# Performance work log

Hardware: AMD Instinct MI355X
Metric: run time of the kernel (lower is better)

Reference implementation:

```python
import math
import jax, jax.numpy as jnp
from jax import lax

D_MODEL = 1024
BATCH = 16
SEQ = 2048
DEPTH = 2
DEC_BATCH = 8
DEC_SEQ = 2048

HY_WIDTH = D_MODEL // 2
HY_ORDER = 2
FILT_EMB = 33
FILT_BANDS = (FILT_EMB - 1) // 2
FILT_HIDDEN = 64
DECAY_TARGET = 1e-2
FAST_DECAY_PCT = 0.3
SLOW_DECAY_PCT = 1.5
N_DIR = 2
HEAD_DIM = 64
N_Q_HEADS = (D_MODEL // 2) // HEAD_DIM
N_KV_HEADS = 2
GQA_GROUP = N_Q_HEADS // N_KV_HEADS
WINDOW = 128
BLOCK = 128
ROPE_THETA = 10000.0
ATTN_WIDTH = N_Q_HEADS * HEAD_DIM
KV_WIDTH = N_KV_HEADS * HEAD_DIM
HY_COLS = (HY_ORDER + 1) * HY_WIDTH
IN_COLS = HY_COLS + ATTN_WIDTH + 2 * KV_WIDTH + 2 * D_MODEL
SPLITS = (HY_COLS, HY_COLS + ATTN_WIDTH, HY_COLS + ATTN_WIDTH + KV_WIDTH,
          HY_COLS + ATTN_WIDTH + 2 * KV_WIDTH, HY_COLS + ATTN_WIDTH + 2 * KV_WIDTH + D_MODEL)
PEER_HEADS = 8
N_KEYS = 128
N_EXPERTS = N_KEYS * N_KEYS
PEER_TOPK = 16
PEER_QDIM = 256
PEER_HALF = PEER_QDIM // 2
PEER_CHUNK = 128
EPS = 1e-6


def rmsnorm(x, gain):
    x32 = x.astype(jnp.float32)
    y = x32 * lax.rsqrt(jnp.mean(x32 * x32, axis=-1, keepdims=True) + EPS)
    return y.astype(x.dtype) * gain


def rope(x):
    L = x.shape[1]
    inv = ROPE_THETA ** (-jnp.arange(0, HEAD_DIM, 2, dtype=jnp.float32) / HEAD_DIM)
    ang = jnp.arange(L, dtype=jnp.float32)[:, None] * inv[None, :]
    cos = jnp.cos(ang)[None, :, None, :]
    sin = jnp.sin(ang)[None, :, None, :]
    x32 = x.astype(jnp.float32)
    x1, x2 = x32[..., :HEAD_DIM // 2], x32[..., HEAD_DIM // 2:]
    return jnp.concatenate([x1 * cos - x2 * sin, x2 * cos + x1 * sin], axis=-1).astype(x.dtype)


def implicit_filters(L, w1, b1, freq, w2, b2, w3):
    f32 = jnp.float32
    t = jnp.linspace(0.0, 1.0, L, dtype=f32)[:, None]
    w = 2.0 * math.pi * jnp.arange(L, dtype=f32)[:, None] / L
    bands = jnp.linspace(1e-4, FILT_BANDS - 1, FILT_BANDS, dtype=f32)[None, :]
    z = jnp.concatenate([t, jnp.cos(bands * w), -jnp.sin(bands * w)], axis=-1)
    fr = freq.astype(f32)
    a = jnp.sin(fr * (z @ w1.astype(f32) + b1.astype(f32)))
    a = jnp.sin(fr * (a @ w2.astype(f32) + b2.astype(f32)))
    hf = (a @ w3.astype(f32)).reshape(L, HY_ORDER, N_DIR, HY_WIDTH)
    max_decay = math.log(DECAY_TARGET) / FAST_DECAY_PCT
    min_decay = math.log(DECAY_TARGET) / SLOW_DECAY_PCT
    deltas = jnp.linspace(min_decay, max_decay, HY_WIDTH, dtype=f32)
    hf = hf * jnp.exp(-t * jnp.abs(deltas))[:, None, None, :]
    h_full = jnp.concatenate([hf[:, :, 0], jnp.zeros((1, HY_ORDER, HY_WIDTH), f32), hf[:0:-1, :, 1]], axis=0)
    return jnp.fft.rfft(h_full, axis=0)


def fftconv(u, Hf, bias):
    L = u.shape[1]
    u32 = u.astype(jnp.float32)
    U = jnp.fft.rfft(u32, n=2 * L, axis=1)
    y = jnp.fft.irfft(U * Hf[None], n=2 * L, axis=1)[:, :L]
    return (y + u32 * bias.astype(jnp.float32)).astype(u.dtype)


def window_attention(q, k, v, sink):
    B, L = q.shape[0], q.shape[1]
    nb = L // BLOCK
    qb = q.reshape(B, nb, BLOCK, N_KV_HEADS, GQA_GROUP, HEAD_DIM)
    pad = ((0, 0), (BLOCK, BLOCK), (0, 0), (0, 0))
    kp = jnp.pad(k, pad).reshape(B, nb + 2, BLOCK, N_KV_HEADS, HEAD_DIM)
    vp = jnp.pad(v, pad).reshape(B, nb + 2, BLOCK, N_KV_HEADS, HEAD_DIM)
    kb = jnp.concatenate([kp[:, :-2], kp[:, 1:-1], kp[:, 2:]], axis=2)
    vb = jnp.concatenate([vp[:, :-2], vp[:, 1:-1], vp[:, 2:]], axis=2)
    s = jnp.einsum('bnqkgd,bnjkd->bnkgqj', qb, kb).astype(jnp.float32) * (HEAD_DIM ** -0.5)
    blk = jnp.arange(nb)[:, None, None] * BLOCK
    qpos = blk + jnp.arange(BLOCK)[None, :, None]
    kpos = blk - BLOCK + jnp.arange(3 * BLOCK)[None, None, :]
    valid = (jnp.abs(kpos - qpos) <= WINDOW) & (kpos >= 0) & (kpos < L)
    s = jnp.where(valid[None, :, None, None], s, -jnp.inf)
    sk = sink.astype(jnp.float32).reshape(N_KV_HEADS, GQA_GROUP)[None, None, :, :, None, None]
    m = jnp.maximum(jnp.max(s, axis=-1, keepdims=True), sk)
    p = jnp.exp(s - m)
    p = p / (jnp.sum(p, axis=-1, keepdims=True) + jnp.exp(sk - m))
    o = jnp.einsum('bnkgqj,bnjkd->bnqkgd', p.astype(v.dtype), vb)
    return o.reshape(B, L, ATTN_WIDTH)


def token_mixer(h, w_in, conv_w, conv_b, f_w1, f_b1, f_freq, f_w2, f_b2, f_w3, f_bias,
                q_gain, k_gain, sink, w_pa, w_pb, w_out):
    B, L, _ = h.shape
    z = h @ w_in
    hy, q, k, v, ga, gb = jnp.split(z, SPLITS, axis=-1)
    hp = jnp.pad(hy, ((0, 0), (1, 1), (0, 0)))
    hy = hp[:, :-2] * conv_w[0] + hp[:, 1:-1] * conv_w[1] + hp[:, 2:] * conv_w[2] + conv_b
    v0, x1, x2 = jnp.split(hy, HY_ORDER + 1, axis=-1)
    Hf = implicit_filters(L, f_w1, f_b1, f_freq, f_w2, f_b2, f_w3)
    zz = x1 * fftconv(v0, Hf[:, 0], f_bias[0])
    ya = x2 * fftconv(zz, Hf[:, 1], f_bias[1])
    q = rope(rmsnorm(q.reshape(B, L, N_Q_HEADS, HEAD_DIM), q_gain))
    k = rope(rmsnorm(k.reshape(B, L, N_KV_HEADS, HEAD_DIM), k_gain))
    v = v.reshape(B, L, N_KV_HEADS, HEAD_DIM)
    yb = window_attention(q, k, v, sink)
    merged = jax.nn.sigmoid(ga) * (ya @ w_pa) + jax.nn.sigmoid(gb) * (yb @ w_pb)
    return merged @ w_out


def peer(h, wq, k1, k2, u_tab, v_tab):
    B, L, D = h.shape
    T = B * L
    ht = h.reshape(T, D)
    q = (ht @ wq).reshape(T, PEER_HEADS, PEER_QDIM)
    s1 = jnp.einsum('thd,nd->thn', q[..., :PEER_HALF], k1).astype(jnp.float32)
    s2 = jnp.einsum('thd,nd->thn', q[..., PEER_HALF:], k2).astype(jnp.float32)
    v1, i1 = lax.top_k(s1, PEER_TOPK)
    v2, i2 = lax.top_k(s2, PEER_TOPK)
    cand = (v1[..., :, None] + v2[..., None, :]).reshape(T, PEER_HEADS, PEER_TOPK * PEER_TOPK)
    vs, ic = lax.top_k(cand, PEER_TOPK)
    e1 = jnp.take_along_axis(i1, ic // PEER_TOPK, axis=-1)
    e2 = jnp.take_along_axis(i2, ic % PEER_TOPK, axis=-1)
    idx = e1 * N_KEYS + e2
    g = jax.nn.softmax(vs, axis=-1).astype(h.dtype)
    nc = T // PEER_CHUNK

    def chunk(args):
        xc, ec, gc = args
        a = jnp.einsum('td,thkd->thk', xc, u_tab[ec])
        w = gc * jax.nn.gelu(a, approximate=False)
        return jnp.einsum('thk,thkd->td', w, v_tab[ec])

    y = lax.map(chunk, (ht.reshape(nc, PEER_CHUNK, D),
                        idx.reshape(nc, PEER_CHUNK, PEER_HEADS, PEER_TOPK),
                        g.reshape(nc, PEER_CHUNK, PEER_HEADS, PEER_TOPK)))
    return y.reshape(B, L, D)


def trunk(x, c, w_mod, b_mod, g_norm1, g_norm2, w_in, conv_w, conv_b, f_w1, f_b1, f_freq, f_w2, f_b2, f_w3,
          f_bias, q_gain, k_gain, sink, w_pa, w_pb, w_out, peer_wq, peer_k1, peer_k2, peer_u, peer_v):
    for l in range(DEPTH):
        mod = jax.nn.silu(c) @ w_mod[l] + b_mod[l]
        sh1, sc1, gt1, sh2, sc2, gt2 = [m[:, None, :] for m in jnp.split(mod, 6, axis=-1)]
        h = rmsnorm(x, g_norm1[l]) * (1.0 + sc1) + sh1
        x = x + gt1 * token_mixer(h, w_in[l], conv_w[l], conv_b[l], f_w1[l], f_b1[l], f_freq[l], f_w2[l],
                                  f_b2[l], f_w3[l], f_bias[l], q_gain[l], k_gain[l], sink[l],
                                  w_pa[l], w_pb[l], w_out[l])
        h = rmsnorm(x, g_norm2[l]) * (1.0 + sc2) + sh2
        x = x + gt2 * peer(h, peer_wq[l], peer_k1[l], peer_k2[l], peer_u[l], peer_v[l])
    return x


def setup_inputs(seed: int = 0) -> dict:
    key = jax.random.key(seed)
    ks = iter(jax.random.split(key, 32))
    f32 = jnp.float32

    def nrm(shape, scale):
        return jax.random.normal(next(ks), shape, f32) * scale

    def gain(shape):
        return 1.0 + nrm(shape, 0.02)

    D = D_MODEL
    return {
        'x_prompt': nrm((BATCH, SEQ, D), 1.0),
        'x_sample': nrm((DEC_BATCH, DEC_SEQ, D), 1.0),
        'c_prompt': nrm((BATCH, D), 1.0),
        'c_sample': nrm((DEC_BATCH, D), 1.0),
        'w_mod': nrm((DEPTH, D, 6 * D), 0.5 * D ** -0.5),
        'b_mod': nrm((DEPTH, 6 * D), 0.02),
        'g_norm1': gain((DEPTH, D)),
        'g_norm2': gain((DEPTH, D)),
        'w_in': nrm((DEPTH, D, IN_COLS), D ** -0.5),
        'conv_w': nrm((DEPTH, 3, HY_COLS), 3 ** -0.5),
        'conv_b': nrm((DEPTH, HY_COLS), 0.02),
        'f_w1': nrm((DEPTH, FILT_EMB, FILT_HIDDEN), FILT_EMB ** -0.5),
        'f_b1': nrm((DEPTH, FILT_HIDDEN), 0.02),
        'f_freq': gain((DEPTH, FILT_HIDDEN)),
        'f_w2': nrm((DEPTH, FILT_HIDDEN, FILT_HIDDEN), FILT_HIDDEN ** -0.5),
        'f_b2': nrm((DEPTH, FILT_HIDDEN), 0.02),
        'f_w3': nrm((DEPTH, FILT_HIDDEN, HY_ORDER * N_DIR * HY_WIDTH), 0.02),
        'f_bias': nrm((DEPTH, HY_ORDER, HY_WIDTH), 0.5),
        'q_gain': gain((DEPTH, HEAD_DIM)),
        'k_gain': gain((DEPTH, HEAD_DIM)),
        'sink': nrm((DEPTH, N_Q_HEADS), 0.5),
        'w_pa': nrm((DEPTH, HY_WIDTH, D), HY_WIDTH ** -0.5),
        'w_pb': nrm((DEPTH, ATTN_WIDTH, D), ATTN_WIDTH ** -0.5),
        'w_out': nrm((DEPTH, D, D), D ** -0.5),
        'peer_wq': nrm((DEPTH, D, PEER_HEADS * PEER_QDIM), D ** -0.5),
        'peer_k1': nrm((DEPTH, N_KEYS, PEER_HALF), PEER_HALF ** -0.5),
        'peer_k2': nrm((DEPTH, N_KEYS, PEER_HALF), PEER_HALF ** -0.5),
        'peer_u': nrm((DEPTH, N_EXPERTS, D), D ** -0.5),
        'peer_v': nrm((DEPTH, N_EXPERTS, D), PEER_HEADS ** -0.5),
    }


def reference(x_prompt, x_sample, c_prompt, c_sample, w_mod, b_mod, g_norm1, g_norm2, w_in, conv_w, conv_b,
              f_w1, f_b1, f_freq, f_w2, f_b2, f_w3, f_bias, q_gain, k_gain, sink, w_pa, w_pb, w_out,
              peer_wq, peer_k1, peer_k2, peer_u, peer_v):
    y_prompt = trunk(x_prompt, c_prompt, w_mod, b_mod, g_norm1, g_norm2, w_in, conv_w, conv_b, f_w1, f_b1,
                     f_freq, f_w2, f_b2, f_w3, f_bias, q_gain, k_gain, sink, w_pa, w_pb, w_out,
                     peer_wq, peer_k1, peer_k2, peer_u, peer_v)
    y_sample = trunk(x_sample, c_sample, w_mod, b_mod, g_norm1, g_norm2, w_in, conv_w, conv_b, f_w1, f_b1,
                     f_freq, f_w2, f_b2, f_w3, f_bias, q_gain, k_gain, sink, w_pa, w_pb, w_out,
                     peer_wq, peer_k1, peer_k2, peer_u, peer_v)
    return (y_prompt, y_sample)
```

## Files before the change

### kernel.hip

```cpp
#include <hip/hip_runtime.h>
#include <hip/hip_bf16.h>
#include <hip/hip_cooperative_groups.h>
#include <cstdio>
#include <cstdint>
namespace cg = cooperative_groups;

typedef unsigned short bf16_t;
using bf16x8 = __attribute__((ext_vector_type(8))) short;
using f32x16 = __attribute__((ext_vector_type(16))) float;

constexpr int DM = 1024;
constexpr int NB = 24;
constexpr int SEQ = 2048;
constexpr int NTOK = NB * SEQ;
constexpr int NBP = 16;
constexpr int INC = 4352;
constexpr int HYC = 1536;
constexpr int HYW = 512;
constexpr int QKVC = 768;
constexpr int TM = 192;
constexpr int NTILE = NTOK / TM;
constexpr int NTHR = 512;
constexpr int NEXP = 16384;
constexpr int SMEM_BYTES = 155648;
// ... 55 lines not shown
__device__ __forceinline__ void glds16(const bf16_t* g, char* l) {
  __builtin_amdgcn_global_load_lds((const __attribute__((address_space(1))) void*)g, (__attribute__((address_space(3))) void*)l, 16, 0, 0);
}
template <int NT>
__device__ __forceinline__ void gemm_core2(const bf16_t* __restrict__ A, int lda, const bf16_t* __restrict__ B, int ldb,
                                           int K, char* lds, f32x16 (&acc)[3][NT]) {
  constexpr int BROWS = 128 * NT;
  constexpr int STAGE = (192 + BROWS) * 128;
  const int tid = otid();
  const int lane = tid & 63, w = tid >> 6;
  const int wm = w >> 2, wn = w & 3;
#pragma unroll
  for (int i = 0; i < 3; ++i)
#pragma unroll
    for (int n = 0; n < NT; ++n)
#pragma unroll
      for (int j = 0; j < 16; ++j) acc[i][n][j] = 0.f;
  const int lr = lane >> 3, lc = lane & 7;
  const bf16_t* pa[3];
  const bf16_t* pb[2 * NT];
#pragma unroll
  for (int i = 0; i < 3; ++i) {
    const int row = (w + 8 * i) * 8 + lr;
    pa[i] = A + (size_t)row * lda + ((lc ^ ((row >> 1) & 7)) * 8);
  }
#pragma unroll
  for (int i = 0; i < 2 * NT; ++i) {
    const int row = (w + 8 * i) * 8 + lr;
    pb[i] = B + (size_t)row * ldb + ((lc ^ ((row >> 1) & 7)) * 8);
  }
  const int nk = K >> 6;
  lds_barrier();
  {
#pragma unroll
    for (int i = 0; i < 3; ++i) glds16(pa[i], lds + (w + 8 * i) * 1024);
#pragma unroll
    for (int i = 0; i < 2 * NT; ++i) glds16(pb[i], lds + 192 * 128 + (w + 8 * i) * 1024);
  }
  asm volatile("s_waitcnt vmcnt(0)" ::: "memory");
  __syncthreads();
  const int fr = lane & 31, hh = lane >> 5;
  int aoff[3], akey[3], boff[NT], bkey[NT];
#pragma unroll
  for (int mi = 0; mi < 3; ++mi) { const int r = wm * 96 + mi * 32 + fr; aoff[mi] = r * 128; akey[mi] = (r >> 1) & 7; }
#pragma unroll
  for (int ni = 0; ni < NT; ++ni) { const int r = wn * 32 * NT + ni * 32 + fr; boff[ni] = 192 * 128 + r * 128; bkey[ni] = (r >> 1) & 7; }
#pragma unroll 1
  for (int kt = 0; kt < nk; ++kt) {
    if (kt + 1 < nk) {
      char* sb = lds + ((kt + 1) & 1) * STAGE;
      const int ko = (kt + 1) << 6;
#pragma unroll
      for (int i = 0; i < 3; ++i) glds16(pa[i] + ko, sb + (w + 8 * i) * 1024);
#pragma unroll
      for (int i = 0; i < 2 * NT; ++i) glds16(pb[i] + ko, sb + 192 * 128 + (w + 8 * i) * 1024);
    }
    const char* st = lds + (kt & 1) * STAGE;
    bf16x8 afr[2][3], bfr[2][NT];
#pragma unroll
    for (int ni = 0; ni < NT; ++ni) bfr[0][ni] = *(const bf16x8*)(st + boff[ni] + ((hh ^ bkey[ni]) << 4));
#pragma unroll
    for (int mi = 0; mi < 3; ++mi) afr[0][mi] = *(const bf16x8*)(st + aoff[mi] + ((hh ^ akey[mi]) << 4));
#pragma unroll
    for (int kk = 0; kk < 4; ++kk) {
      const int cur = kk & 1, nxt = cur ^ 1;
      if (kk < 3) {
        const int kc = 2 * (kk + 1) + hh;
#pragma unroll
        for (int ni = 0; ni < NT; ++ni) bfr[nxt][ni] = *(const bf16x8*)(st + boff[ni] + ((kc ^ bkey[ni]) << 4));
#pragma unroll
        for (int mi = 0; mi < 3; ++mi) afr[nxt][mi] = *(const bf16x8*)(st + aoff[mi] + ((kc ^ akey[mi]) << 4));
      }
      __builtin_amdgcn_sched_barrier(0);
#pragma unroll
      for (int mi = 0; mi < 3; ++mi)
#pragma unroll
        for (int ni = 0; ni < NT; ++ni) acc[mi][ni] = __builtin_amdgcn_mfma_f32_32x32x16_bf16(afr[cur][mi], bfr[cur][ni], acc[mi][ni], 0, 0, 0);
      __builtin_amdgcn_sched_barrier(0);
    }
    asm volatile("s_waitcnt vmcnt(0)" ::: "memory");
    __syncthreads();
  }
}
#define ACC_ROW(wm, mi, reg, lane) ((wm) * 96 + (mi) * 32 + ((reg) & 3) + 8 * ((reg) >> 2) + 4 * ((lane) >> 5))

template <int NT>
__device__ __forceinline__ void acc_to_lds(const f32x16 (&acc)[3][NT], float* ct, int LD, int half) {
  const int tid_ = otid(); const int lane = tid_ & 63, w = tid_ >> 6, wm = w >> 2, wn = w & 3;
  if (NT == 2 && (wn >> 1) != half) return;
#pragma unroll
  for (int ni = 0; ni < NT; ++ni) {
    const int n = (NT == 2 ? (wn & 1) * 64 : wn * 32) + ni * 32 + (lane & 31);
#pragma unroll
    for (int mi = 0; mi < 3; ++mi)
#pragma unroll
      for (int r = 0; r < 16; ++r) ct[ACC_ROW(wm, mi, r, lane) * LD + n] = acc[mi][ni][r];
  }
}
constexpr int LDT = 196;
template <int NT>
__device__ __forceinline__ void acc_to_lds_T(const f32x16 (&acc)[3][NT], float* ctT, int half) {
  const int tid_ = otid(); const int lane = tid_ & 63, w = tid_ >> 6, wm = w >> 2, wn = w & 3;
  if (NT == 2 && (wn >> 1) != half) return;
#pragma unroll
  for (int ni = 0; ni < NT; ++ni) {
    const int n = (NT == 2 ? (wn & 1) * 64 : wn * 32) + ni * 32 + (lane & 31);
#pragma unroll
    for (int mi = 0; mi < 3; ++mi)
#pragma unroll
      for (int g4 = 0; g4 < 4; ++g4) {
        const int r0 = wm * 96 + mi * 32 + 8 * g4 + 4 * (lane >> 5);
        float4 v; v.x = acc[mi][ni][g4 * 4 + 0]; v.y = acc[mi][ni][g4 * 4 + 1]; v.z = acc[mi][ni][g4 * 4 + 2]; v.w = acc[mi][ni][g4 * 4 + 3];
        *(float4*)(ctT + n * LDT + r0) = v;
      }
  }
}
__device__ __forceinline__ void store_tile_bf16(const float* ct, bf16_t* dst, int ldd, int tok0, int n0) {
#pragma unroll 1
  for (int it = otid(); it < 192 * 16; it += NTHR) {
    const int c8 = it & 15, r = it >> 4;
    const float4 a = *(const float4*)(ct + r * 132 + c8 * 8), b = *(const float4*)(ct + r * 132 + c8 * 8 + 4);
    uint4 o; o.x = pack2(a.x, a.y); o.y = pack2(a.z, a.w); o.z = pack2(b.x, b.y); o.w = pack2(b.z, b.w);
    *(uint4*)(dst + (size_t)(tok0 + r) * ldd + n0 + c8 * 8) = o;
  }
}

__device__ void p0_transpose_tile(const float* __restrict__ src, bf16_t* __restrict__ dst, int R, int C, int tr, int tc, char* smem) {
  float* t = (float*)smem;
  const int tid = otid();
  __syncthreads();
#pragma unroll
  for (int i = 0; i < 8; ++i) {
    int r = (tid >> 6) + 8 * i, c = tid & 63;
    t[r * 65 + c] = src[(size_t)(tr * 64 + r) * C + tc * 64 + c];
  }
  __syncthreads();
#pragma unroll
  for (int i = 0; i < 8; ++i) {
    int cc = (tid >> 6) + 8 * i, rr = tid & 63;
    dst[(size_t)(tc * 64 + cc) * R + tr * 64 + rr] = f2bf(t[rr * 65 + cc]);
  }
}

__device__ void p0_wc_item(const Params& p, int l, int ph, int kt, char* smem) {
  float* wqs = (float*)smem;
  float* ks = wqs + 64 * 129;
  const int tid = otid();
  const float* wq = p.peer_wq + (size_t)l * DM * 2048;
  const float* kk = ((ph & 1) ? p.peer_k2 : p.peer_k1) + (size_t)l * 128 * 128;
  __syncthreads();
  for (int e = tid; e < 64 * 128; e += NTHR) {
    int r = e >> 7, d = e & 127;
    wqs[r * 129 + d] = wq[(size_t)(kt * 64 + r) * 2048 + ph * 128 + d];
  }
  for (int e = tid; e < 128 * 128; e += NTHR) {
    int r = e >> 7, d = e & 127;
    ks[r * 129 + d] = kk[r * 128 + d];
  }
  __syncthreads();
  const int key = tid & 127, k0 = (tid >> 7) * 16;
  float acc[16];
#pragma unroll
  for (int i = 0; i < 16; ++i) acc[i] = 0.f;
  for (int d = 0; d < 128; ++d) {
    float kv = ks[key * 129 + d];
#pragma unroll
// ... 163 lines not shown
  __syncthreads();
  for (int e = tid; e < 2048; e += NTHR) {
    int bi = e >> 10, j = e & 1023;
    int b = b0 + bi; if (b > NB - 1) b = NB - 1;
    const float* m = p.mod + ((size_t)l * NB + b) * 6144 + which * 3072;
    scl[e] = g[j] * (1.f + m[1024 + j]);
    shf[e] = m[j];
  }
  __syncthreads();
  for (int r = w; r < TM; r += 8) {
    const int tok = tok0 + r;
    const int bi = (tok >> 11) - b0;
    const float* xr = from_inputs ? xrow_in(p, tok) : (p.out + (size_t)tok * DM);
    float4 v[4];
    float ss = 0.f;
#pragma unroll
    for (int i = 0; i < 4; ++i) {
      v[i] = *(const float4*)(xr + lane * 4 + 256 * i);
      ss += v[i].x * v[i].x + v[i].y * v[i].y + v[i].z * v[i].z + v[i].w * v[i].w;
    }
    ss = wave_sum(ss);
    const float rs = rsqrtf(ss * (1.f / DM) + 1e-6f);
#pragma unroll
    for (int i = 0; i < 4; ++i) {
      const int j = lane * 4 + 256 * i;
      const float4 sc4 = *(const float4*)(scl + bi * 1024 + j);
      const float4 sh4 = *(const float4*)(shf + bi * 1024 + j);
      uint2 o;
      o.x = pack2(v[i].x * rs * sc4.x + sh4.x, v[i].y * rs * sc4.y + sh4.y);
      o.y = pack2(v[i].z * rs * sc4.z + sh4.z, v[i].w * rs * sc4.w + sh4.w);
      *(uint2*)(p.hbuf + (size_t)tok * DM + j) = o;
    }
  }
  __syncthreads();
}

__device__ void phase_c(const Params& p, int tile, int l, bool from_inputs, char* smem) {
  norm_rows(p, tile, l, 0, from_inputs, smem);
  const int tid = otid();
  const int tok0 = tile * TM;
  const bf16_t* A = p.hbuf + (size_t)tok0 * DM;
  const bf16_t* W = p.WinT + (size_t)l * INC * DM;
  float* ct = (float*)smem;
  f32x16 acc[3][2];
#pragma unroll 1
  for (int nt = 0; nt < 9; ++nt) {
    gemm_core2<2>(A, DM, W + (size_t)nt * 256 * DM, DM, DM, smem, acc);
#pragma unroll 1
    for (int half = 0; half < 2; ++half) {
      const int nc = nt * 2 + half;
      if (nc < 12) {
        acc_to_lds_T<2>(acc, ct, half);
        lds_barrier();
#pragma unroll 1
        for (int it = tid; it < 128 * 24; it += NTHR) {
          const int tg = it % 24, nl = it / 24;
          const float4 a = *(const float4*)(ct + nl * LDT + tg * 8), b4 = *(const float4*)(ct + nl * LDT + tg * 8 + 4);
          uint4 o; o.x = pack2(a.x, a.y); o.y = pack2(a.z, a.w); o.z = pack2(b4.x, b4.y); o.w = pack2(b4.z, b4.w);
          const int tok = tok0 + tg * 8;
          const int b = tok >> 11, sq = tok & 2047;
          *(uint4*)(p.zT + ((size_t)b * HYC + nc * 128 + nl) * SEQ + sq) = o;
        }
      } else {
        acc_to_lds<2>(acc, ct, 132, half);
        lds_barrier();
        store_tile_bf16(ct, p.zqkv, QKVC, tok0, nc * 128 - HYC);
      }
      lds_barrier();
    }
  }
}

__device__ __forceinline__ void load_conv8(const bf16_t* __restrict__ zrow, int s0, float w0, float w1, float w2, float cb, float (&o)[8]) {
  uint4 v = *(const uint4*)(zrow + s0);
  float z[10];
  z[0] = (s0 > 0) ? bf2f(zrow[s0 - 1]) : 0.f;
  z[1] = lo2f(v.x); z[2] = hi2f(v.x); z[3] = lo2f(v.y); z[4] = hi2f(v.y);
  z[5] = lo2f(v.z); z[6] = hi2f(v.z); z[7] = lo2f(v.w); z[8] = hi2f(v.w);
  z[9] = (s0 + 8 < SEQ) ? bf2f(zrow[s0 + 8]) : 0.f;
#pragma unroll
  for (int i = 0; i < 8; ++i) o[i] = z[i] * w0 + z[i + 1] * w1 + z[i + 2] * w2 + cb;
}

typedef short s16x4 __attribute__((ext_vector_type(4)));
__device__ __forceinline__ s16x4 tr_read4(const bf16_t* lds_ptr) {
  return __builtin_amdgcn_ds_read_tr16_b64_v4i16((__attribute__((address_space(3))) s16x4*)(lds_ptr));
}

constexpr int HY_GS_ELEMS = 4112;
constexpr int HY_US_ROWS = 2072;
__device__ __forceinline__ void hyena_load_g(const Params& p, int l, int o, int c, bf16_t* Gs, int tid) {
  const bf16_t* g = p.Gf + ((size_t)((l * 2 + o) * 512 + c)) * 4096;
  *(uint4*)(Gs + 8 + tid * 8) = *(const uint4*)(g + tid * 8);
  if (tid == 0) { unsigned z = 0; asm volatile("" : "+v"(z)); const uint4 z4 = make_uint4(z, z, z, z); *(uint4*)Gs = z4; *(uint4*)(Gs + 4104) = z4; }
}

__device__ __forceinline__ void hyena_kloop(const bf16_t* Gs, const bf16_t* us, int rho, int lane, f32x16 (&acc)[8]) {
#pragma unroll
  for (int a = 0; a < 8; ++a)
#pragma unroll
    for (int j = 0; j < 16; ++j) acc[a][j] = 0.f;
  const int i = lane & 31, hh = lane >> 5;
  const bf16_t* ga = Gs + (2040 - 8 * i + 8 * hh) - 1792;
  const int l16 = lane & 15, q = l16 >> 2, pq = l16 & 3, g4 = lane >> 4;
  const bf16_t* ub = us + (rho + 8 * (g4 >> 1) + q) * 24 + 16 * (g4 & 1) + 4 * pq;
#pragma unroll 1
  for (int kap = 0; kap < 129; ++kap) {
    const s16x4 b0 = tr_read4(ub + kap * 384);
    const s16x4 b1 = tr_read4(ub + kap * 384 + 96);
    bf16x8 bfrag;
    bfrag[0] = b0[0]; bfrag[1] = b0[1]; bfrag[2] = b0[2]; bfrag[3] = b0[3];
    bfrag[4] = b1[0]; bfrag[5] = b1[1]; bfrag[6] = b1[2]; bfrag[7] = b1[3];
#pragma unroll
    for (int a = 0; a < 8; ++a) {
      const bf16x8 af = *(const bf16x8*)(ga + kap * 16 + 256 * (7 - a));
      acc[a] = __builtin_amdgcn_mfma_f32_32x32x16_bf16(af, bfrag, acc[a], 0, 0, 0);
    }
  }
}

__device__ __forceinline__ void hyena_acc_to_us(const f32x16 (&acc)[8], bf16_t* us, int rho, int lane) {
  const int n = lane & 31, hh = lane >> 5;
  if (n < 24) {
#pragma unroll
    for (int a = 0; a < 8; ++a)
#pragma unroll
      for (int r = 0; r < 16; ++r) {
        const int t = 256 * a + rho + 8 * ((r & 3) + 8 * (r >> 2) + 4 * hh);
        us[(t + 16) * 24 + n] = f2bf(acc[a][r]);
      }
  }
}

__device__ void hyena_item(const Params& p, int l, int c, char* smem) {
  bf16_t* Gs = (bf16_t*)smem;
  bf16_t* us = (bf16_t*)(smem + 8256);
  const int tid = otid();
  const int lane = tid & 63, w = tid >> 6;
  const float* cw = p.conv_w + (size_t)l * 3 * HYC;
  const float* cbp = p.conv_b + (size_t)l * HYC;
  __syncthreads();
  hyena_load_g(p, l, 0, c, Gs, tid);
  {
    unsigned z = 0; asm volatile("" : "+v"(z)); const uint4 z4 = make_uint4(z, z, z, z);
    if (tid < 48) *(uint4*)(us + tid * 8) = z4;
    else if (tid < 48 + 26) *(uint4*)(us + 2064 * 24 + (tid - 48) * 8) = z4;
  }
  {
    const float w0 = cw[c], w1 = cw[HYC + c], w2 = cw[2 * HYC + c], cb = cbp[c];
#pragma unroll 1
    for (int qq = tid; qq < 24 * 256; qq += NTHR) {
      const int b = qq % 24, s0 = (qq / 24) * 8;
      float v[8];
      load_conv8(p.zT + ((size_t)b * HYC + c) * SEQ, s0, w0, w1, w2, cb, v);
#pragma unroll
      for (int i = 0; i < 8; ++i) us[(s0 + i + 16) * 24 + b] = f2bf(v[i]);
    }
  }
  __syncthreads();
  f32x16 acc[8];
#pragma unroll 1
  for (int o = 0; o < 2; ++o) {
    hyena_kloop(Gs, us, w, lane, acc);
    __syncthreads();
    hyena_acc_to_us(acc, us, w, lane);
    if (o == 0) hyena_load_g(p, l, 1, c, Gs, tid);
    __syncthreads();
    const int xc = (o == 0 ? 512 : 1024) + c;
    const float xw0 = cw[xc], xw1 = cw[HYC + xc], xw2 = cw[2 * HYC + xc], xcb = cbp[xc];
#pragma unroll 1
    for (int qq = tid; qq < 24 * 256; qq += NTHR) {
      const int b = qq % 24, s0 = (qq / 24) * 8;
      float xv[8];
      load_conv8(p.zT + ((size_t)b * HYC + xc) * SEQ, s0, xw0, xw1, xw2, xcb, xv);
      if (o == 0) {
#pragma unroll
        for (int i = 0; i < 8; ++i) {
          bf16_t* e = us + (s0 + i + 16) * 24 + b;
          *e = f2bf(bf2f(*e) * xv[i]);
        }
      } else {
        float r[8];
#pragma unroll
        for (int i = 0; i < 8; ++i) r[i] = bf2f(us[(s0 + i + 16) * 24 + b]) * xv[i];
        uint4 pk; pk.x = pack2(r[0], r[1]); pk.y = pack2(r[2], r[3]); pk.z = pack2(r[4], r[5]); pk.w = pack2(r[6], r[7]);
        *(uint4*)(p.yaT + ((size_t)b * HYW + c) * SEQ + s0) = pk;
      }
    }
    __syncthreads();
  }
}

__device__ void attn_item(const Params& p, int l, int item, char* smem) {
  constexpr int KS = 72, VS = 96;
  bf16_t* Ks = (bf16_t*)smem;
  bf16_t* Vs = Ks + 384 * KS;
  const int tid = otid();
  const int lane = tid & 63, w = tid >> 6;
  const int kh = item & 1, qb = (item >> 1) & 15, b = item >> 5;
  const int kpos0 = qb * 128 - 128;
  __syncthreads();
  if (tid < 384) {
    const int r = tid, kpos = kpos0 + r;
    if (kpos >= 0 && kpos < SEQ) {
      const bf16_t* kr = p.zqkv + ((size_t)(b * SEQ + kpos)) * QKVC + 512 + kh * 64;
      float kf[64];
      float ss = 0.f;
#pragma unroll
      for (int c8 = 0; c8 < 8; ++c8) {
        uint4 v = *(const uint4*)(kr + c8 * 8);
        kf[c8 * 8 + 0] = lo2f(v.x); kf[c8 * 8 + 1] = hi2f(v.x); kf[c8 * 8 + 2] = lo2f(v.y); kf[c8 * 8 + 3] = hi2f(v.y);
        kf[c8 * 8 + 4] = lo2f(v.z); kf[c8 * 8 + 5] = hi2f(v.z); kf[c8 * 8 + 6] = lo2f(v.w); kf[c8 * 8 + 7] = hi2f(v.w);
      }
#pragma unroll
      for (int d = 0; d < 64; ++d) ss += kf[d] * kf[d];
      const float rs = rsqrtf(ss * (1.f / 64.f) + 1e-6f);
      const float* kg = p.k_gain + l * 64;
#pragma unroll
      for (int d = 0; d < 64; ++d) kf[d] = kf[d] * rs * kg[d];
      const float* rp = p.rope + (size_t)kpos * 64;
#pragma unroll
      for (int i = 0; i < 32; ++i) {
        const float cs = rp[i * 2], sn = rp[i * 2 + 1];
        const float a = kf[i], bb = kf[i + 32];
        kf[i] = a * cs - bb * sn; kf[i + 32] = bb * cs + a * sn;
      }
#pragma unroll
      for (int c8 = 0; c8 < 8; ++c8) {
        uint4 pk;
        pk.x = pack2(kf[c8 * 8 + 0], kf[c8 * 8 + 1]); pk.y = pack2(kf[c8 * 8 + 2], kf[c8 * 8 + 3]);
        pk.z = pack2(kf[c8 * 8 + 4], kf[c8 * 8 + 5]); pk.w = pack2(kf[c8 * 8 + 6], kf[c8 * 8 + 7]);
        *(uint4*)(Ks + r * KS + c8 * 8) = pk;
      }
    }
  }
#pragma unroll 1
  for (int e = tid; e < 384 * 8; e += NTHR) {
    const int r = e >> 3, c8 = e & 7, kpos = kpos0 + r;
    if (kpos >= 0 && kpos < SEQ)
      *(uint4*)(Vs + r * VS + c8 * 8) = *(const uint4*)(p.zqkv + ((size_t)(b * SEQ + kpos)) * QKVC + 640 + kh * 64 + c8 * 8);
  }
  __syncthreads();
  const int hl = w & 3, qh = w >> 2;
  const int head = kh * 4 + hl;
  const int n = lane & 31, hh = lane >> 5;
  const int Q0 = qb * 128 + 64 * qh;
  bf16x8 qf[2][4];
#pragma unroll
  for (int nt = 0; nt < 2; ++nt) {
    const int qpos = Q0 + 32 * nt + n;
    const bf16_t* qr = p.zqkv + ((size_t)(b * SEQ + qpos)) * QKVC + head * 64;
    float qv[4][8];
    float ss = 0.f;
#pragma unroll
    for (int kk = 0; kk < 4; ++kk) {
      uint4 v = *(const uint4*)(qr + 16 * kk + 8 * hh);
      qv[kk][0] = lo2f(v.x); qv[kk][1] = hi2f(v.x); qv[kk][2] = lo2f(v.y); qv[kk][3] = hi2f(v.y);
      qv[kk][4] = lo2f(v.z); qv[kk][5] = hi2f(v.z); qv[kk][6] = lo2f(v.w); qv[kk][7] = hi2f(v.w);
#pragma unroll
      for (int j = 0; j < 8; ++j) ss += qv[kk][j] * qv[kk][j];
    }
    ss += __shfl_xor(ss, 32, 64);
    const float rs = rsqrtf(ss * (1.f / 64.f) + 1e-6f) * 0.125f;
    const float* qg = p.q_gain + l * 64;
#pragma unroll
    for (int kk = 0; kk < 4; ++kk)
#pragma unroll
      for (int j = 0; j < 8; ++j) qv[kk][j] *= rs * qg[16 * kk + 8 * hh + j];
    const float* rp = p.rope + (size_t)qpos * 64;
// ... 24 lines not shown
  const int l16 = lane & 15, tq = l16 >> 2, tp = l16 & 3, g4 = lane >> 4;
  const bf16_t* vbase = Vs + (4 * (g4 >> 1) + tq) * VS + 16 * (g4 & 1) + 4 * tp;
#pragma unroll 1
  for (int kt = 2 * qh; kt < 2 * qh + 10; ++kt) {
    const int kp_t = kpos0 + 32 * kt;
    if (kp_t < 0 || kp_t >= SEQ) continue;
    bf16x8 kfr[4];
#pragma unroll
    for (int kk = 0; kk < 4; ++kk) kfr[kk] = *(const bf16x8*)(Ks + (32 * kt + n) * KS + 16 * kk + 8 * hh);
    bf16x8 pf[2][2];
#pragma unroll
    for (int nt = 0; nt < 2; ++nt) {
      f32x16 S;
#pragma unroll
      for (int r = 0; r < 16; ++r) S[r] = 0.f;
#pragma unroll
      for (int kk = 0; kk < 4; ++kk) S = __builtin_amdgcn_mfma_f32_32x32x16_bf16(kfr[kk], qf[nt][kk], S, 0, 0, 0);
      const int qpos = Q0 + 32 * nt + n;
      float mloc = -INFINITY;
#pragma unroll
      for (int r = 0; r < 16; ++r) {
        const int kpos = kp_t + (r & 3) + 8 * (r >> 2) + 4 * hh;
        int dd = kpos - qpos; dd = dd < 0 ? -dd : dd;
        S[r] = (dd <= 128) ? S[r] : -INFINITY;
        mloc = fmaxf(mloc, S[r]);
      }
      mloc = fmaxf(mloc, __shfl_xor(mloc, 32, 64));
      const float mnew = fmaxf(mrun[nt], mloc);
      const float corr = __expf(mrun[nt] - mnew);
      mrun[nt] = mnew;
      float psum = 0.f;
#pragma unroll
      for (int r = 0; r < 16; ++r) { S[r] = __expf(S[r] - mnew); psum += S[r]; }
      lsum[nt] = lsum[nt] * corr + psum;
#pragma unroll
      for (int dm = 0; dm < 2; ++dm)
#pragma unroll
        for (int r = 0; r < 16; ++r) O[dm][nt][r] *= corr;
#pragma unroll
      for (int s2 = 0; s2 < 2; ++s2)
#pragma unroll
        for (int j = 0; j < 8; ++j) pf[nt][s2][j] = (short)f2bf(S[8 * s2 + j]);
    }
#pragma unroll
    for (int dm = 0; dm < 2; ++dm)
#pragma unroll
      for (int s2 = 0; s2 < 2; ++s2) {
        const bf16_t* vp = vbase + (32 * kt + 16 * s2) * VS + 32 * dm;
        const s16x4 v0 = tr_read4(vp);
        const s16x4 v1 = tr_read4(vp + 8 * VS);
        bf16x8 vf;
        vf[0] = v0[0]; vf[1] = v0[1]; vf[2] = v0[2]; vf[3] = v0[3];
        vf[4] = v1[0]; vf[5] = v1[1]; vf[6] = v1[2]; vf[7] = v1[3];
#pragma unroll
        for (int nt = 0; nt < 2; ++nt) O[dm][nt] = __builtin_amdgcn_mfma_f32_32x32x16_bf16(vf, pf[nt][s2], O[dm][nt], 0, 0, 0);
      }
  }
#pragma unroll
  for (int nt = 0; nt < 2; ++nt) {
    const float ltot = lsum[nt] + __shfl_xor(lsum[nt], 32, 64);
    const float inv = 1.f / ltot;
    const int qpos = Q0 + 32 * nt + n;
    bf16_t* yo = p.yb + ((size_t)(b * SEQ + qpos)) * 512 + head * 64;
#pragma unroll
    for (int dm = 0; dm < 2; ++dm)
#pragma unroll
      for (int g = 0; g < 4; ++g) {
        uint2 o;
        o.x = pack2(O[dm][nt][4 * g + 0] * inv, O[dm][nt][4 * g + 1] * inv);
        o.y = pack2(O[dm][nt][4 * g + 2] * inv, O[dm][nt][4 * g + 3] * inv);
        *(uint2*)(yo + 32 * dm + 8 * g + 4 * hh) = o;
      }
  }
}

typedef float f32x2 __attribute__((ext_vector_type(2)));
__device__ void table_item(const Params& p, int l, int it) {
  const int tid = otid();
  const int lane = tid & 63, w = tid >> 6;
  const int which = it >> 9, r0 = (it & 511) * 32 + w * 4;
  const float* src = (which ? p.peer_v : p.peer_u) + (size_t)l * NEXP * DM;
  unsigned char* dst = which ? p.tabV8 : p.tabU8;
  float* sc = which ? p.sclV : p.sclU;
#pragma unroll 1
  for (int rr = 0; rr < 4; ++rr) {
    const int e = r0 + rr;
    float4 v[4];
    float mx = 0.f;
#pragma unroll
    for (int i = 0; i < 4; ++i) {
      v[i] = *(const float4*)(src + (size_t)e * DM + lane * 4 + 256 * i);
      mx = fmaxf(mx, fmaxf(fmaxf(fabsf(v[i].x), fabsf(v[i].y)), fmaxf(fabsf(v[i].z), fabsf(v[i].w))));
    }
#pragma unroll
    for (int m = 32; m >= 1; m >>= 1) mx = fmaxf(mx, __shfl_xor(mx, m, 64));
    const float scale = (mx > 0.f) ? 440.f / mx : 1.f;
#pragma unroll
    for (int i = 0; i < 4; ++i) {
      int pk = __builtin_amdgcn_cvt_pk_fp8_f32(v[i].x * scale, v[i].y * scale, 0, false);
      pk = __builtin_amdgcn_cvt_pk_fp8_f32(v[i].z * scale, v[i].w * scale, pk, true);
      const int x = 2 * i + (lane >> 5);
      *(int*)(dst + ((size_t)x * NEXP + e) * 128 + (lane & 31) * 4) = pk;
    }
    if (lane == 0) sc[e] = (mx > 0.f) ? mx * (1.f / 440.f) : 1.f;
  }
}

constexpr int DE_N_HY = 512, DE_N_AT = 768, DE_N_TB = 1024;
__device__ void phase_de(const Params& p, int l, char* smem) {
  for (int it = blockIdx.x; it < DE_N_HY + DE_N_AT + DE_N_TB; it += gridDim.x) {
    if (it < DE_N_HY) hyena_item(p, l, it, smem);
    else if (it < DE_N_HY + DE_N_AT) attn_item(p, l, it - DE_N_HY, smem);
    else table_item(p, l, it - DE_N_HY - DE_N_AT);
  }
}

__device__ void phase_f(const Params& p, int tile, int l, bool from_inputs, char* smem) {
  const int tid = otid();
  const int tok0 = tile * TM;
#pragma unroll 1
  for (int e = tid; e < TM * 64; e += NTHR) {
    const int r = e % TM, cg8 = e / TM;
    const int tok = tok0 + r, b = tok >> 11, sq = tok & 2047;
    const bf16_t* src = p.yaT + ((size_t)b * HYW + cg8 * 8) * SEQ + sq;
    uint4 o;
    o.x = (unsigned)src[0] | ((unsigned)src[SEQ] << 16);
    o.y = (unsigned)src[2 * SEQ] | ((unsigned)src[3 * SEQ] << 16);
    o.z = (unsigned)src[4 * SEQ] | ((unsigned)src[5 * SEQ] << 16);
    o.w = (unsigned)src[6 * SEQ] | ((unsigned)src[7 * SEQ] << 16);
    *(uint4*)(p.yatok + (size_t)tok * HYW + cg8 * 8) = o;
  }
  __syncthreads();
  const bf16_t* Ah = p.hbuf + (size_t)tok0 * DM;
  const bf16_t* Aya = p.yatok + (size_t)tok0 * HYW;
  const bf16_t* Ayb = p.yb + (size_t)tok0 * HYW;
  const bf16_t* Win = p.WinT + (size_t)l * INC * DM;
  const bf16_t* Wpa = p.WpaT + (size_t)l * DM * HYW;
  const bf16_t* Wpb = p.WpbT + (size_t)l * DM * HYW;
  float* ct = (float*)smem;
  f32x16 acc[3][1], sg[3];
  unsigned* aux = (unsigned*)(smem + 101376) + tid;
#pragma unroll 1
  for (int nc = 0; nc < 8; ++nc) {
    gemm_core2<1>(Ah, DM, Win + (size_t)(2304 + nc * 128) * DM, DM, DM, smem, acc);
#pragma unroll
    for (int mi = 0; mi < 3; ++mi)
#pragma unroll
      for (int q = 0; q < 8; ++q)
        aux[(mi * 8 + q) * 512] = pack2(__builtin_amdgcn_rcpf(1.f + __expf(-acc[mi][0][2 * q])), __builtin_amdgcn_rcpf(1.f + __expf(-acc[mi][0][2 * q + 1])));
    gemm_core2<1>(Aya, HYW, Wpa + (size_t)(nc * 128) * HYW, HYW, HYW, smem, acc);
#pragma unroll
    for (int mi = 0; mi < 3; ++mi)
#pragma unroll
      for (int q = 0; q < 8; ++q) {
        const unsigned g = aux[(mi * 8 + q) * 512];
        aux[(mi * 8 + q) * 512] = pack2(lo2f(g) * acc[mi][0][2 * q], hi2f(g) * acc[mi][0][2 * q + 1]);
      }
    gemm_core2<1>(Ah, DM, Win + (size_t)(3328 + nc * 128) * DM, DM, DM, smem, acc);
#pragma unroll
    for (int mi = 0; mi < 3; ++mi)
#pragma unroll
      for (int r = 0; r < 16; ++r) sg[mi][r] = __builtin_amdgcn_rcpf(1.f + __expf(-acc[mi][0][r]));
    gemm_core2<1>(Ayb, HYW, Wpb + (size_t)(nc * 128) * HYW, HYW, HYW, smem, acc);
#pragma unroll
    for (int mi = 0; mi < 3; ++mi)
#pragma unroll
      for (int q = 0; q < 8; ++q) {
        const unsigned g = aux[(mi * 8 + q) * 512];
        acc[mi][0][2 * q] = lo2f(g) + sg[mi][2 * q] * acc[mi][0][2 * q];
        acc[mi][0][2 * q + 1] = hi2f(g) + sg[mi][2 * q + 1] * acc[mi][0][2 * q + 1];
      }
    acc_to_lds<1>(acc, ct, 132, 0);
    lds_barrier();
    store_tile_bf16(ct, p.merged, DM, tok0, nc * 128);
  }
  __syncthreads();
  const bf16_t* Am = p.merged + (size_t)tok0 * DM;
  const bf16_t* Wo = p.WoutT + (size_t)l * DM * DM;
  f32x16 acc2[3][2];
#pragma unroll 1
  for (int nt = 0; nt < 4; ++nt) {
    gemm_core2<2>(Am, DM, Wo + (size_t)(nt * 256) * DM, DM, DM, smem, acc2);
#pragma unroll 1
    for (int half = 0; half < 2; ++half) {
      acc_to_lds<2>(acc2, ct, 132, half);
      lds_barrier();
#pragma unroll 1
      for (int it = tid; it < 192 * 32; it += NTHR) {
        const int c4 = it & 31, r = it >> 5;
        const int tok = tok0 + r, b = tok >> 11;
        const int n = nt * 256 + half * 128 + c4 * 4;
        const float4 a = *(const float4*)(ct + r * 132 + c4 * 4);
        const float4 gt = *(const float4*)(p.mod + ((size_t)l * NB + b) * 6144 + 2048 + n);
        const float* xs = from_inputs ? xrow_in(p, tok) : (p.out + (size_t)tok * DM);
        float4 xo = *(const float4*)(xs + n);
        xo.x += gt.x * a.x; xo.y += gt.y * a.y; xo.z += gt.z * a.z; xo.w += gt.w * a.w;
        *(float4*)(p.out + (size_t)tok * DM + n) = xo;
      }
      lds_barrier();
    }
  }
  __syncthreads();
}

__device__ __forceinline__ void sort16_desc(float (&v)[16]) {
#pragma unroll
  for (int k = 2; k <= 16; k <<= 1)
#pragma unroll
    for (int j = k >> 1; j >= 1; j >>= 1)
#pragma unroll
      for (int i = 0; i < 16; ++i) {
        const int l = i ^ j;
        if (l > i) {
          const float hi = fmaxf(v[i], v[l]), lo = fminf(v[i], v[l]);
          if ((i & k) == 0) { v[i] = hi; v[l] = lo; } else { v[i] = lo; v[l] = hi; }
        }
      }
}
__device__ __forceinline__ void merge16_desc(float (&top)[16], const float (&g)[16]) {
#pragma unroll
  for (int i = 0; i < 16; ++i) top[i] = fmaxf(top[i], g[15 - i]);
#pragma unroll
  for (int j = 8; j >= 1; j >>= 1)
#pragma unroll
    for (int i = 0; i < 16; ++i) {
      const int l = i ^ j;
      if (l > i) { const float hi = fmaxf(top[i], top[l]), lo = fminf(top[i], top[l]); top[i] = hi; top[l] = lo; }
    }
}
__device__ __forceinline__ void topk_insert(float (&key)[16], float kx) {
#pragma unroll
  for (int i = 0; i < 16; ++i) {
    const float hi = fmaxf(key[i], kx);
    kx = fminf(key[i], kx);
    key[i] = hi;
  }
}

__device__ void phase_g(const Params& p, int tile, int l, char* smem) {
  norm_rows(p, tile, l, 1, false, smem);
  const int tid = otid();
  const int tok0 = tile * TM;
  const bf16_t* Ah = p.hbuf + (size_t)tok0 * DM;
  const bf16_t* Wc = p.WcT + (size_t)l * 2048 * DM;
  float* sc = (float*)smem;
  f32x16 acc[3][2];
  float v1k[16], v2k[16];
#pragma unroll 1
  for (int ch = 0; ch < 16; ++ch) {
    if ((ch & 1) == 0) gemm_core2<2>(Ah, DM, Wc + (size_t)(ch * 128) * DM, DM, DM, smem, acc);
    acc_to_lds<2>(acc, sc, 129, ch & 1);
    __syncthreads();
    if (tid < TM) {
      float key[16];
      const float* row = sc + tid * 129;
// ... 346 lines not shown
```

Baseline: 7.160 ms.

## Fuse gate and branch GEMM pairs, software-pipeline Hyena k-loop, batch conv and table loads

Adds a gemm_f1 routine that computes two 128-column GEMMs in one pass, either the two gate-logit projections sharing A, or the two branch projections with split K. This replaces four separate GEMM calls per column chunk in the merge phase and keeps the sigmoid gates in registers instead of spilling them to LDS. The Hyena convolution k-loop is double-buffered so fragment loads overlap the MFMAs. The short-conv and fp8 table-quantization loops issue several global loads before computing, to hide memory latency. The cost is higher register pressure, which may lower occupancy or cause spills.

```diff
diff --git a/kernel.hip b/kernel.hip
--- a/kernel.hip
+++ b/kernel.hip
@@ -161,6 +161,83 @@
     __syncthreads();
   }
 }
+template <int MODE>
+__device__ __forceinline__ void gemm_f1(const bf16_t* __restrict__ A0, const bf16_t* __restrict__ A1, int lda,
+                                        const bf16_t* __restrict__ B0, const bf16_t* __restrict__ B1, int ldb,
+                                        char* lds, f32x16 (&acc)[3][2]) {
+  constexpr int STAGE = (192 + 256) * 128;
+  const int tid = otid();
+  const int lane = tid & 63, w = tid >> 6;
+  const int wm = w >> 2, wn = w & 3;
+#pragma unroll
+  for (int i = 0; i < 3; ++i)
+#pragma unroll
+    for (int n = 0; n < 2; ++n)
+#pragma unroll
+      for (int j = 0; j < 16; ++j) acc[i][n][j] = 0.f;
+  const int lr = lane >> 3, lc = lane & 7;
+  const bool hi = (w >= 4);
+  int aofs[3];
+  const bf16_t* pb[4];
+#pragma unroll
+  for (int i = 0; i < 3; ++i) {
+    const int row = (w + 8 * i) * 8 + lr;
+    aofs[i] = row * lda + ((lc ^ ((row >> 1) & 7)) * 8);
+  }
+#pragma unroll
+  for (int i = 0; i < 4; ++i) {
+    const int rb = (w + 8 * i) * 8 + lr;
+    const int srow = i * 32 + (w & 3) * 8 + lr;
+    pb[i] = (hi ? B1 : B0) + (size_t)srow * ldb + ((lc ^ ((rb >> 1) & 7)) * 8);
+  }
+  constexpr int NK = 16;
+  auto issue = [&](int kt) {
+    char* sb = lds + (kt & 1) * STAGE;
+    const bf16_t* Ab = (MODE == 2 && kt >= 8) ? A1 : A0;
+    const int ka = (MODE == 2) ? ((kt & 7) << 6) : (kt << 6);
+#pragma unroll
+    for (int i = 0; i < 3; ++i) glds16(Ab + aofs[i] + ka, sb + (w + 8 * i) * 1024);
+    if (MODE == 1 || ((kt >= 8) == hi)) {
+#pragma unroll
+      for (int i = 0; i < 4; ++i) glds16(pb[i] + ka, sb + 192 * 128 + (w + 8 * i) * 1024);
+    }
+  };
+  lds_barrier();
+  issue(0);
+  asm volatile("s_waitcnt vmcnt(0)" ::: "memory");
+  __syncthreads();
+  const int fr = lane & 31, hh = lane >> 5;
+  int aoff[3], akey[3], boff[2], bkey[2];
+#pragma unroll
+  for (int mi = 0; mi < 3; ++mi) { const int r = wm * 96 + mi * 32 + fr; aoff[mi] = r * 128; akey[mi] = (r >> 1) & 7; }
+#pragma unroll
+  for (int ni = 0; ni < 2; ++ni) { const int r = wn * 64 + ni * 32 + fr; boff[ni] = 192 * 128 + r * 128; bkey[ni] = (r >> 1) & 7; }
+#pragma unroll
+  for (int hf = 0; hf < 2; ++hf) {
+#pragma unroll 1
+    for (int kt = hf * 8; kt < hf * 8 + 8; ++kt) {
+      if (kt + 1 < NK) issue(kt + 1);
+      const char* st = lds + (kt & 1) * STAGE;
+#pragma unroll
+      for (int kk = 0; kk < 4; ++kk) {
+        const int kc = 2 * kk + hh;
+        bf16x8 bfr[2];
+#pragma unroll
+        for (int ni = 0; ni < 2; ++ni) if (MODE == 1 || ni == hf) bfr[ni] = *(const bf16x8*)(st + boff[ni] + ((kc ^ bkey[ni]) << 4));
+#pragma unroll
+        for (int mi = 0; mi < 3; ++mi) {
+          const bf16x8 afr = *(const bf16x8*)(st + aoff[mi] + ((kc ^ akey[mi]) << 4));
+#pragma unroll
+          for (int ni = 0; ni < 2; ++ni)
+            if (MODE == 1 || ni == hf) acc[mi][ni] = __builtin_amdgcn_mfma_f32_32x32x16_bf16(afr, bfr[ni], acc[mi][ni], 0, 0, 0);
+        }
+      }
+      asm volatile("s_waitcnt vmcnt(0)" ::: "memory");
+      __syncthreads();
+    }
+  }
+}
+
 #define ACC_ROW(wm, mi, reg, lane) ((wm) * 96 + (mi) * 32 + ((reg) & 3) + 8 * ((reg) >> 2) + 4 * ((lane) >> 5))
 
 template <int NT>
@@ -490,6 +567,22 @@
   for (int i = 0; i < 8; ++i) o[i] = z[i] * w0 + z[i + 1] * w1 + z[i + 2] * w2 + cb;
 }
 
+struct Conv8In { uint4 v; unsigned short l, r; };
+__device__ __forceinline__ void conv8_load(const bf16_t* __restrict__ zrow, int s0, Conv8In& c) {
+  c.v = *(const uint4*)(zrow + s0);
+  c.l = (s0 > 0) ? zrow[s0 - 1] : (unsigned short)0;
+  c.r = (s0 + 8 < SEQ) ? zrow[s0 + 8] : (unsigned short)0;
+}
+__device__ __forceinline__ void conv8_eval(const Conv8In& c, float w0, float w1, float w2, float cb, float (&o)[8]) {
+  float z[10];
+  z[0] = bf2f(c.l);
+  z[1] = lo2f(c.v.x); z[2] = hi2f(c.v.x); z[3] = lo2f(c.v.y); z[4] = hi2f(c.v.y);
+  z[5] = lo2f(c.v.z); z[6] = hi2f(c.v.z); z[7] = lo2f(c.v.w); z[8] = hi2f(c.v.w);
+  z[9] = bf2f(c.r);
+#pragma unroll
+  for (int i = 0; i < 8; ++i) o[i] = z[i] * w0 + z[i + 1] * w1 + z[i + 2] * w2 + cb;
+}
+
 typedef short s16x4 __attribute__((ext_vector_type(4)));
 __device__ __forceinline__ s16x4 tr_read4(const bf16_t* lds_ptr) {
   return __builtin_amdgcn_ds_read_tr16_b64_v4i16((__attribute__((address_space(3))) s16x4*)(lds_ptr));
@@ -512,19 +605,31 @@
   const bf16_t* ga = Gs + (2040 - 8 * i + 8 * hh) - 1792;
   const int l16 = lane & 15, q = l16 >> 2, pq = l16 & 3, g4 = lane >> 4;
   const bf16_t* ub = us + (rho + 8 * (g4 >> 1) + q) * 24 + 16 * (g4 & 1) + 4 * pq;
-#pragma unroll 1
-  for (int kap = 0; kap < 129; ++kap) {
+  bf16x8 af[2][8], bf[2];
+  auto load_frags = [&](int kap, int buf) {
     const s16x4 b0 = tr_read4(ub + kap * 384);
     const s16x4 b1 = tr_read4(ub + kap * 384 + 96);
-    bf16x8 bfrag;
-    bfrag[0] = b0[0]; bfrag[1] = b0[1]; bfrag[2] = b0[2]; bfrag[3] = b0[3];
-    bfrag[4] = b1[0]; bfrag[5] = b1[1]; bfrag[6] = b1[2]; bfrag[7] = b1[3];
-#pragma unroll
-    for (int a = 0; a < 8; ++a) {
-      const bf16x8 af = *(const bf16x8*)(ga + kap * 16 + 256 * (7 - a));
-      acc[a] = __builtin_amdgcn_mfma_f32_32x32x16_bf16(af, bfrag, acc[a], 0, 0, 0);
-    }
-  }
+    bf[buf][0] = b0[0]; bf[buf][1] = b0[1]; bf[buf][2] = b0[2]; bf[buf][3] = b0[3];
+    bf[buf][4] = b1[0]; bf[buf][5] = b1[1]; bf[buf][6] = b1[2]; bf[buf][7] = b1[3];
+#pragma unroll
+    for (int a = 0; a < 8; ++a) af[buf][a] = *(const bf16x8*)(ga + kap * 16 + 256 * (7 - a));
+  };
+  load_frags(0, 0);
+#pragma unroll 1
+  for (int kap = 0; kap < 128; kap += 2) {
+    load_frags(kap + 1, 1);
+    __builtin_amdgcn_sched_barrier(0);
+#pragma unroll
+    for (int a = 0; a < 8; ++a) acc[a] = __builtin_amdgcn_mfma_f32_32x32x16_bf16(af[0][a], bf[0], acc[a], 0, 0, 0);
+    __builtin_amdgcn_sched_barrier(0);
+    load_frags(kap + 2, 0);
+    __builtin_amdgcn_sched_barrier(0);
+#pragma unroll
+    for (int a = 0; a < 8; ++a) acc[a] = __builtin_amdgcn_mfma_f32_32x32x16_bf16(af[1][a], bf[1], acc[a], 0, 0, 0);
+    __builtin_amdgcn_sched_barrier(0);
+  }
+#pragma unroll
+  for (int a = 0; a < 8; ++a) acc[a] = __builtin_amdgcn_mfma_f32_32x32x16_bf16(af[0][a], bf[0], acc[a], 0, 0, 0);
 }
 
 __device__ __forceinline__ void hyena_acc_to_us(const f32x16 (&acc)[8], bf16_t* us, int rho, int lane) {
@@ -557,12 +662,22 @@
   {
     const float w0 = cw[c], w1 = cw[HYC + c], w2 = cw[2 * HYC + c], cb = cbp[c];
 #pragma unroll 1
-    for (int qq = tid; qq < 24 * 256; qq += NTHR) {
-      const int b = qq % 24, s0 = (qq / 24) * 8;
-      float v[8];
-      load_conv8(p.zT + ((size_t)b * HYC + c) * SEQ, s0, w0, w1, w2, cb, v);
-#pragma unroll
-      for (int i = 0; i < 8; ++i) us[(s0 + i + 16) * 24 + b] = f2bf(v[i]);
+    for (int q0 = tid; q0 < 24 * 256; q0 += 4 * NTHR) {
+      Conv8In cin[4];
+#pragma unroll
+      for (int j = 0; j < 4; ++j) {
+        const int qq = q0 + j * NTHR;
+        conv8_load(p.zT + ((size_t)(qq % 24) * HYC + c) * SEQ, (qq / 24) * 8, cin[j]);
+      }
+#pragma unroll
+      for (int j = 0; j < 4; ++j) {
+        const int qq = q0 + j * NTHR;
+        const int b = qq % 24, s0 = (qq / 24) * 8;
+        float v[8];
+        conv8_eval(cin[j], w0, w1, w2, cb, v);
+#pragma unroll
+        for (int i = 0; i < 8; ++i) us[(s0 + i + 16) * 24 + b] = f2bf(v[i]);
+      }
     }
   }
   __syncthreads();
@@ -577,22 +692,32 @@
     const int xc = (o == 0 ? 512 : 1024) + c;
     const float xw0 = cw[xc], xw1 = cw[HYC + xc], xw2 = cw[2 * HYC + xc], xcb = cbp[xc];
 #pragma unroll 1
-    for (int qq = tid; qq < 24 * 256; qq += NTHR) {
-      const int b = qq % 24, s0 = (qq / 24) * 8;
-      float xv[8];
-      load_conv8(p.zT + ((size_t)b * HYC + xc) * SEQ, s0, xw0, xw1, xw2, xcb, xv);
-      if (o == 0) {
-#pragma unroll
-        for (int i = 0; i < 8; ++i) {
-          bf16_t* e = us + (s0 + i + 16) * 24 + b;
-          *e = f2bf(bf2f(*e) * xv[i]);
+    for (int q0 = tid; q0 < 24 * 256; q0 += 4 * NTHR) {
+      Conv8In cin[4];
+#pragma unroll
+      for (int j = 0; j < 4; ++j) {
+        const int qq = q0 + j * NTHR;
+        conv8_load(p.zT + ((size_t)(qq % 24) * HYC + xc) * SEQ, (qq / 24) * 8, cin[j]);
+      }
+#pragma unroll
+      for (int j = 0; j < 4; ++j) {
+        const int qq = q0 + j * NTHR;
+        const int b = qq % 24, s0 = (qq / 24) * 8;
+        float xv[8];
+        conv8_eval(cin[j], xw0, xw1, xw2, xcb, xv);
+        if (o == 0) {
+#pragma unroll
+          for (int i = 0; i < 8; ++i) {
+            bf16_t* e = us + (s0 + i + 16) * 24 + b;
+            *e = f2bf(bf2f(*e) * xv[i]);
+          }
+        } else {
+          float r[8];
+#pragma unroll
+          for (int i = 0; i < 8; ++i) r[i] = bf2f(us[(s0 + i + 16) * 24 + b]) * xv[i];
+          uint4 pk; pk.x = pack2(r[0], r[1]); pk.y = pack2(r[2], r[3]); pk.z = pack2(r[4], r[5]); pk.w = pack2(r[6], r[7]);
+          *(uint4*)(p.yaT + ((size_t)b * HYW + c) * SEQ + s0) = pk;
         }
-      } else {
-        float r[8];
-#pragma unroll
-        for (int i = 0; i < 8; ++i) r[i] = bf2f(us[(s0 + i + 16) * 24 + b]) * xv[i];
-        uint4 pk; pk.x = pack2(r[0], r[1]); pk.y = pack2(r[2], r[3]); pk.z = pack2(r[4], r[5]); pk.w = pack2(r[6], r[7]);
-        *(uint4*)(p.yaT + ((size_t)b * HYW + c) * SEQ + s0) = pk;
       }
     }
     __syncthreads();
@@ -783,23 +908,25 @@
   const float* src = (which ? p.peer_v : p.peer_u) + (size_t)l * NEXP * DM;
   unsigned char* dst = which ? p.tabV8 : p.tabU8;
   float* sc = which ? p.sclV : p.sclU;
-#pragma unroll 1
+  float4 v[4][4];
+#pragma unroll
+  for (int rr = 0; rr < 4; ++rr)
+#pragma unroll
+    for (int i = 0; i < 4; ++i) v[rr][i] = *(const float4*)(src + (size_t)(r0 + rr) * DM + lane * 4 + 256 * i);
+#pragma unroll
   for (int rr = 0; rr < 4; ++rr) {
     const int e = r0 + rr;
-    float4 v[4];
     float mx = 0.f;
 #pragma unroll
-    for (int i = 0; i < 4; ++i) {
-      v[i] = *(const float4*)(src + (size_t)e * DM + lane * 4 + 256 * i);
-      mx = fmaxf(mx, fmaxf(fmaxf(fabsf(v[i].x), fabsf(v[i].y)), fmaxf(fabsf(v[i].z), fabsf(v[i].w))));
-    }
+    for (int i = 0; i < 4; ++i)
+      mx = fmaxf(mx, fmaxf(fmaxf(fabsf(v[rr][i].x), fabsf(v[rr][i].y)), fmaxf(fabsf(v[rr][i].z), fabsf(v[rr][i].w))));
 #pragma unroll
     for (int m = 32; m >= 1; m >>= 1) mx = fmaxf(mx, __shfl_xor(mx, m, 64));
     const float scale = (mx > 0.f) ? 440.f / mx : 1.f;
 #pragma unroll
     for (int i = 0; i < 4; ++i) {
-      int pk = __builtin_amdgcn_cvt_pk_fp8_f32(v[i].x * scale, v[i].y * scale, 0, false);
-      pk = __builtin_amdgcn_cvt_pk_fp8_f32(v[i].z * scale, v[i].w * scale, pk, true);
+      int pk = __builtin_amdgcn_cvt_pk_fp8_f32(v[rr][i].x * scale, v[rr][i].y * scale, 0, false);
+      pk = __builtin_amdgcn_cvt_pk_fp8_f32(v[rr][i].z * scale, v[rr][i].w * scale, pk, true);
       const int x = 2 * i + (lane >> 5);
       *(int*)(dst + ((size_t)x * NEXP + e) * 128 + (lane & 31) * 4) = pk;
     }
@@ -839,39 +966,32 @@
   const bf16_t* Wpa = p.WpaT + (size_t)l * DM * HYW;
   const bf16_t* Wpb = p.WpbT + (size_t)l * DM * HYW;
   float* ct = (float*)smem;
-  f32x16 acc[3][1], sg[3];
-  unsigned* aux = (unsigned*)(smem + 101376) + tid;
+  f32x16 acc[3][2];
+  unsigned sgp[3][2][8];
 #pragma unroll 1
   for (int nc = 0; nc < 8; ++nc) {
-    gemm_core2<1>(Ah, DM, Win + (size_t)(2304 + nc * 128) * DM, DM, DM, smem, acc);
+    gemm_f1<1>(Ah, Ah, DM, Win + (size_t)(2304 + nc * 128) * DM, Win + (size_t)(3328 + nc * 128) * DM, DM, smem, acc);
 #pragma unroll
     for (int mi = 0; mi < 3; ++mi)
 #pragma unroll
-      for (int q = 0; q < 8; ++q)
-        aux[(mi * 8 + q) * 512] = pack2(__builtin_amdgcn_rcpf(1.f + __expf(-acc[mi][0][2 * q])), __builtin_amdgcn_rcpf(1.f + __expf(-acc[mi][0][2 * q + 1])));
-    gemm_core2<1>(Aya, HYW, Wpa + (size_t)(nc * 128) * HYW, HYW, HYW, smem, acc);
-#pragma unroll
-    for (int mi = 0; mi < 3; ++mi)
-#pragma unroll
-      for (int q = 0; q < 8; ++q) {
-        const unsigned g = aux[(mi * 8 + q) * 512];
-        aux[(mi * 8 + q) * 512] = pack2(lo2f(g) * acc[mi][0][2 * q], hi2f(g) * acc[mi][0][2 * q + 1]);
-      }
-    gemm_core2<1>(Ah, DM, Win + (size_t)(3328 + nc * 128) * DM, DM, DM, smem, acc);
-#pragma unroll
-    for (int mi = 0; mi < 3; ++mi)
-#pragma unroll
-      for (int r = 0; r < 16; ++r) sg[mi][r] = __builtin_amdgcn_rcpf(1.f + __expf(-acc[mi][0][r]));
-    gemm_core2<1>(Ayb, HYW, Wpb + (size_t)(nc * 128) * HYW, HYW, HYW, smem, acc);
-#pragma unroll
-    for (int mi = 0; mi < 3; ++mi)
-#pragma unroll
-      for (int q = 0; q < 8; ++q) {
-        const unsigned g = aux[(mi * 8 + q) * 512];
-        acc[mi][0][2 * q] = lo2f(g) + sg[mi][2 * q] * acc[mi][0][2 * q];
-        acc[mi][0][2 * q + 1] = hi2f(g) + sg[mi][2 * q + 1] * acc[mi][0][2 * q + 1];
-      }
-    acc_to_lds<1>(acc, ct, 132, 0);
+      for (int ni = 0; ni < 2; ++ni)
+#pragma unroll
+        for (int q = 0; q < 8; ++q)
+          sgp[mi][ni][q] = pack2(__builtin_amdgcn_rcpf(1.f + __expf(-acc[mi][ni][2 * q])), __builtin_amdgcn_rcpf(1.f + __expf(-acc[mi][ni][2 * q + 1])));
+    gemm_f1<2>(Aya, Ayb, HYW, Wpa + (size_t)(nc * 128) * HYW, Wpb + (size_t)(nc * 128) * HYW, HYW, smem, acc);
+    {
+      const int tid_ = otid(); const int lane = tid_ & 63, w = tid_ >> 6, wm = w >> 2, wn = w & 3;
+      const int n = wn * 32 + (lane & 31);
+#pragma unroll
+      for (int mi = 0; mi < 3; ++mi)
+#pragma unroll
+        for (int q = 0; q < 8; ++q) {
+          const float m0 = lo2f(sgp[mi][0][q]) * acc[mi][0][2 * q] + lo2f(sgp[mi][1][q]) * acc[mi][1][2 * q];
+          const float m1 = hi2f(sgp[mi][0][q]) * acc[mi][0][2 * q + 1] + hi2f(sgp[mi][1][q]) * acc[mi][1][2 * q + 1];
+          ct[ACC_ROW(wm, mi, 2 * q, lane) * 132 + n] = m0;
+          ct[ACC_ROW(wm, mi, 2 * q + 1, lane) * 132 + n] = m1;
+        }
+    }
     lds_barrier();
     store_tile_bf16(ct, p.merged, DM, tok0, nc * 128);
   }
```

Result: faster. 6.844 ms (-4.4%).
